# Kernel tuning notes

Measured on AMD Instinct MI355X. Metric: run time of the kernel, lower is better.

The kernel has to match this reference:

```python
import math
import jax
import jax.numpy as jnp
from jax import lax

D_MODEL = 2048
BATCH = 32
SEQ = 256
DEPTH = 2
DEC_BATCH = 4
DEC_SEQ = 4096

GRID_W = 64
N_EVEN = (DEPTH + 1) // 2
N_ODD = DEPTH // 2
EPS = 1e-6

D_HY = D_MODEL // 2
HY_EMB = 33
HY_FH = 64
HY_TARGET = 1e-2
HY_FAST = 0.3
HY_SLOW = 1.5

D_RW = D_MODEL // 2
RW_HEAD = 64
RW_H = D_RW // RW_HEAD
RW_W_LORA = 64
RW_A_LORA = 64
RW_G_LORA = 128
RW_GN_EPS = 64e-5
RW_IN = 3 * D_RW + 2 * RW_W_LORA + 2 * RW_A_LORA + RW_G_LORA
EV_IN = 3 * D_HY + RW_IN

GLA_H = 4
GLA_DK = D_MODEL // 2
GLA_DV = D_MODEL
GLA_HK = GLA_DK // GLA_H
GLA_HV = GLA_DV // GLA_H
GLA_GK_RANK = 16
GLA_GATE_NORM = 16.0
GLA_CHUNK = 64
OD_IN = 2 * GLA_DK + 2 * GLA_DV + 2 * GLA_GK_RANK

D_FF = 5632


def rms_norm(x, g, eps=EPS):
    xf = x.astype(jnp.float32)
    y = xf * lax.rsqrt(jnp.mean(jnp.square(xf), axis=-1, keepdims=True) + eps)
    return (y * g.astype(jnp.float32)).astype(x.dtype)


def adaln(cond, w, b):
    mod = (jax.nn.silu(cond) @ w + b)[:, None, :]
    return jnp.split(mod, 6, axis=-1)


def modulate(h, shift, scale):
    return h * (1 + scale) + shift


def neighbour_mean(x):
    xp = jnp.pad(x, ((0, 0), (1, 1), (0, 0)))
    return 0.5 * (xp[:, :-2] + xp[:, 2:])


def conv1d_centred(x, w, b):
    xp = jnp.pad(x, ((0, 0), (1, 1), (0, 0)))
    return xp[:, :-2] * w[0] + xp[:, 1:-1] * w[1] + xp[:, 2:] * w[2] + b


def dwconv_grid(x, w, rows, cols):
    B, L, C = x.shape
    gp = jnp.pad(x.reshape(B, rows, cols, C), ((0, 0), (1, 1), (1, 1), (0, 0)))
    y = sum(gp[:, i:i + rows, j:j + cols] * w[i, j] for i in range(3) for j in range(3))
    return y.reshape(B, L, C)


def hyena_filter(L, w1, b1, w2, b2, w3, freq):
    f32 = jnp.float32
    pos = jnp.arange(L, dtype=f32)[:, None]
    t = pos / max(L - 1, 1)
    bands = (HY_EMB - 1) // 2
    fb = jnp.linspace(1e-4, bands - 1, bands, dtype=f32)
    ang = (2.0 * math.pi / L) * pos * fb
    z = jnp.concatenate([t, jnp.cos(ang), -jnp.sin(ang)], axis=-1)
    h = jnp.sin(freq[0].astype(f32) * (z @ w1.astype(f32) + b1.astype(f32)))
    h = jnp.sin(freq[1].astype(f32) * (h @ w2.astype(f32) + b2.astype(f32)))
    h = (h @ w3.astype(f32)).reshape(L, 2, D_HY)
    deltas = jnp.abs(jnp.linspace(math.log(HY_TARGET) / HY_SLOW, math.log(HY_TARGET) / HY_FAST, D_HY, dtype=f32))
    h = h * jnp.exp(-t[:, :, None] * deltas)
    filt = jnp.concatenate([h[:, 0], jnp.zeros((1, D_HY), f32), jnp.flip(h[1:, 1], axis=0)], axis=0)
    return filt / jnp.sum(jnp.abs(filt), axis=0, keepdims=True)


def fft_long_conv(u, filt, bias):
    L = u.shape[1]
    uf = u.astype(jnp.float32)
    y = jnp.fft.irfft(jnp.fft.rfft(uf, n=2 * L, axis=1) * jnp.fft.rfft(filt, n=2 * L, axis=0)[None], n=2 * L, axis=1)[:, :L]
    return (y + uf * bias.astype(jnp.float32)).astype(u.dtype)


def hyena_mixer(P, short_w, short_b, w1, b1, w2, b2, w3, freq, bias):
    L = P.shape[1]
    x0, x1, v = jnp.split(conv1d_centred(P, short_w, short_b), 3, axis=-1)
    filt = hyena_filter(L, w1, b1, w2, b2, w3, freq)
    return x0 * fft_long_conv(x1 * v, filt, bias)


def rwkv7_scan(S0, r, w, k, v, kk, a):
    def step(S, inp):
        r_t, w_t, k_t, v_t, kk_t, a_t = inp
        sa = jnp.einsum('bhvk,bhk->bhv', S, -kk_t)
        S = S * w_t[:, :, None, :] + sa[..., None] * (kk_t * a_t)[:, :, None, :] + v_t[..., None] * k_t[:, :, None, :]
        return S, jnp.einsum('bhvk,bhk->bhv', S, r_t)
    xs = tuple(jnp.moveaxis(t, 1, 0) for t in (r, w, k, v, kk, a))
    S, ys = lax.scan(step, S0.astype(jnp.float32), xs)
    return S, jnp.moveaxis(ys, 0, 1)


def rwkv7_mixer(P, S0, mu, w0, w2, a0, a2, g2, k_k, k_a, r_k, ln_w, ln_b):
    f32 = jnp.float32
    B, L, _ = P.shape
    P = P + mu * (neighbour_mean(P) - P)
    r, k, v, wd, ad, gd = jnp.split(P, [D_RW, 2 * D_RW, 3 * D_RW, 3 * D_RW + 2 * RW_W_LORA, 3 * D_RW + 2 * RW_W_LORA + 2 * RW_A_LORA], axis=-1)
    wd = wd.reshape(B, L, 2, RW_W_LORA)
    ad = ad.reshape(B, L, 2, RW_A_LORA)
    w_log = -jax.nn.softplus(-(w0 + jnp.einsum('bldr,drc->bldc', jnp.tanh(wd), w2)).astype(f32)) - 0.5
    decay = jnp.exp(-jnp.exp(w_log))
    a = jax.nn.sigmoid((a0 + jnp.einsum('bldr,drc->bldc', ad, a2)).astype(f32))
    g = jax.nn.sigmoid(gd) @ g2

    def heads(t):
        return t.astype(f32).reshape(t.shape[:-1] + (RW_H, RW_HEAD))

    r_h, v_h = heads(r), heads(v)
    kk = heads(k * k_k)
    kk = kk * lax.rsqrt(jnp.sum(kk * kk, axis=-1, keepdims=True) + 1e-12)
    k_dir = heads(k[:, :, None, :] * (1 + (a - 1) * k_a))
    decay_h, a_h = heads(decay), heads(a)

    def flip(t):
        return jnp.flip(t, axis=1)

    S_f, y_f = rwkv7_scan(S0[:, 0], r_h, decay_h[:, :, 0], k_dir[:, :, 0], v_h, kk, a_h[:, :, 0])
    S_b, y_b = rwkv7_scan(S0[:, 1], flip(r_h), flip(decay_h[:, :, 1]), flip(k_dir[:, :, 1]), flip(v_h), flip(kk), flip(a_h[:, :, 1]))
    y = y_f + flip(y_b)
    mean = jnp.mean(y, axis=-1, keepdims=True)
    var = jnp.var(y, axis=-1, keepdims=True)
    y = ((y - mean) * lax.rsqrt(var + RW_GN_EPS)).reshape(B, L, D_RW) * ln_w + ln_b
    bonus = jnp.einsum('blhn,bldhn,hn->blh', r_h, k_dir, r_k.astype(f32))[..., None] * v_h
    out = (y + bonus.reshape(B, L, D_RW)) * g
    return out.astype(P.dtype), jnp.stack([S_f, S_b], axis=1).astype(P.dtype)


def gla_chunked(q, k, v, lg, S0):
    f32 = jnp.float32
    B, L, H, K = q.shape
    V = v.shape[-1]
    C = GLA_CHUNK
    n = L // C

    def chunks(t):
        return t.astype(f32).reshape(B, n, C, H, t.shape[-1])

    qc, kc, vc, lgc = chunks(q), chunks(k), chunks(v), chunks(lg)
    b = jnp.cumsum(lgc, axis=2)
    b_ref = b[:, :, C // 2 - 1:C // 2]
    scores = jnp.einsum('bnthk,bnshk->bnhts', qc * jnp.exp(b - b_ref), kc * jnp.exp(b_ref - b))
    causal = jnp.tril(jnp.ones((C, C), dtype=bool))
    scores = jnp.where(causal, scores, 0.0)
    o_intra = jnp.einsum('bnhts,bnshv->bnthv', scores, vc)
    b_last = b[:, :, -1:]
    q_dec = qc * jnp.exp(b)
    k_dec = kc * jnp.exp(b_last - b)
    chunk_decay = jnp.exp(b_last[:, :, 0])

    def step(S, inp):
        q_t, k_t, v_t, d_t = inp
        o = jnp.einsum('bthk,bhkv->bthv', q_t, S)
        S = S * d_t[..., None] + jnp.einsum('bthk,bthv->bhkv', k_t, v_t)
        return S, o

    xs = tuple(jnp.moveaxis(t, 1, 0) for t in (q_dec, k_dec, vc, chunk_decay))
    S, o_inter = lax.scan(step, S0.astype(f32), xs)
    o = o_intra + jnp.moveaxis(o_inter, 0, 1)
    return S, o.reshape(B, L, H, V)


def gla_mixer(P, S0, gk2, gk_b, norm_w):
    f32 = jnp.float32
    B, L, _ = P.shape
    q, k, v, g, gkd = jnp.split(P, [GLA_DK, 2 * GLA_DK, 2 * GLA_DK + GLA_DV, 2 * GLA_DK + 2 * GLA_DV], axis=-1)
    gkd = gkd.reshape(B, L, 2, GLA_GK_RANK)
    lg = jax.nn.log_sigmoid((jnp.einsum('bldr,drk->bldk', gkd, gk2) + gk_b).astype(f32)) / GLA_GATE_NORM
    qh = q.reshape(B, L, GLA_H, GLA_HK) * (GLA_HK ** -0.5)
    kh = k.reshape(B, L, GLA_H, GLA_HK)
    vh = v.reshape(B, L, GLA_H, GLA_HV)
    lgh = lg.reshape(B, L, 2, GLA_H, GLA_HK)

    def flip(t):
        return jnp.flip(t, axis=1)

    S_f, o_f = gla_chunked(qh, kh, vh, lgh[:, :, 0], S0[:, 0])
    S_b, o_b = gla_chunked(flip(qh), flip(kh), flip(vh), flip(lgh[:, :, 1]), S0[:, 1])
    o = o_f + flip(o_b)
    o = o * lax.rsqrt(jnp.mean(o * o, axis=-1, keepdims=True) + EPS) * norm_w.astype(f32)
    out = o.reshape(B, L, GLA_DV) * jax.nn.silu(g.astype(f32))
    return out.astype(P.dtype), jnp.stack([S_f, S_b], axis=1).astype(P.dtype)


def channel_mixer(h, w_up, conv_w, w_down, rows, cols):
    u_gate, u_val = jnp.split(h @ w_up, 2, axis=-1)
    return (jax.nn.silu(dwconv_grid(u_gate, conv_w, rows, cols)) * u_val) @ w_down


def residual_block(x, mods, grid, S0, mixer, g_mix, g_ffn, w_up, conv_w, w_down):
    sh1, sc1, gt1, sh2, sc2, gt2 = mods
    y, S = mixer(modulate(rms_norm(x, g_mix), sh1, sc1), S0)
    x = x + gt1 * y
    h = modulate(rms_norm(x, g_ffn), sh2, sc2)
    x = x + gt2 * channel_mixer(h, w_up, conv_w, w_down, grid[0], grid[1])
    return x, S


def setup_inputs(seed: int = 0) -> dict:
    key = jax.random.key(seed)
    ks = iter(jax.random.split(key, 64))
    f32 = jnp.float32
    D = D_MODEL

    def nrm(shape, scale):
        return scale * jax.random.normal(next(ks), shape, f32)

    def near_one(shape):
        return 1.0 + nrm(shape, 0.05)

    def unif(shape, lo, hi):
        return jax.random.uniform(next(ks), shape, f32, lo, hi)

    return {
        'x_prompt': nrm((BATCH, SEQ, D), 1.0),
        'x_sample': nrm((DEC_BATCH, DEC_SEQ, D), 1.0),
        'state_rwkv': nrm((DEC_BATCH, N_EVEN, 2, RW_H, RW_HEAD, RW_HEAD), 0.5),
        'state_gla': nrm((DEC_BATCH, N_ODD, 2, GLA_H, GLA_HK, GLA_HV), 0.5),
        'c': nrm((DEC_BATCH, D), 1.0),
        'c_ctx': nrm((D,), 1.0),
        'w_ada': nrm((DEPTH, D, 6 * D), 0.5 * D ** -0.5),
        'b_ada': nrm((DEPTH, 6 * D), 0.02),
        'norm_mix': near_one((DEPTH, D)),
        'norm_ffn': near_one((DEPTH, D)),
        'ffn_w_up': nrm((DEPTH, D, 2 * D_FF), D ** -0.5),
        'ffn_conv': nrm((DEPTH, 3, 3, D_FF), 1.0 / 3.0),
        'ffn_w_down': nrm((DEPTH, D_FF, D), D_FF ** -0.5),
        'norm_final': near_one((D,)),
        'ev_w_in': nrm((N_EVEN, D, EV_IN), D ** -0.5),
        'ev_w_out': nrm((N_EVEN, D_HY + D_RW, D), (D_HY + D_RW) ** -0.5),
        'hy_short_w': nrm((N_EVEN, 3, 3 * D_HY), 3 ** -0.5),
        'hy_short_b': nrm((N_EVEN, 3 * D_HY), 0.02),
        'hy_w1': nrm((N_EVEN, HY_EMB, HY_FH), HY_EMB ** -0.5),
        'hy_b1': nrm((N_EVEN, HY_FH), 0.1),
        'hy_w2': nrm((N_EVEN, HY_FH, HY_FH), HY_FH ** -0.5),
        'hy_b2': nrm((N_EVEN, HY_FH), 0.1),
        'hy_w3': nrm((N_EVEN, HY_FH, 2 * D_HY), HY_FH ** -0.5),
# ... rest of the reference not shown
```

## Files before the change

kernel.hip:

```cpp
#include <hip/hip_runtime.h>
#include <hip/hip_cooperative_groups.h>
#include <cstdio>
namespace cg = cooperative_groups;

#define DEV __device__ __forceinline__
#define LAS __attribute__((address_space(3)))
typedef unsigned short u16;
typedef short bf16x8 __attribute__((ext_vector_type(8)));
typedef float f32x4 __attribute__((ext_vector_type(4)));
typedef float f32x16 __attribute__((ext_vector_type(16)));
typedef unsigned u32x2 __attribute__((ext_vector_type(2)));
typedef unsigned u32x4 __attribute__((ext_vector_type(4)));

constexpr int NTOK = 24576, NTP = 8192, DM = 2048;
constexpr int LDP0 = 6656, LDP1 = 6400, LDU = 11264, DFF = 5632;
constexpr size_t OFF_WIN = 0, OFF_WOUT = 27262976, OFF_WUP = 35651584, OFF_WDN = OFF_WUP + 46137344;
constexpr size_t OFF_A = 104857600, OFF_BIG = 205520896;
constexpr size_t OFF_P = OFF_BIG, OFF_RW = OFF_BIG + 327155712, OFF_UT = OFF_RW + 201326592, OFF_GS = OFF_UT + 50331648, OFF_GP = OFF_GS + 16777216;
constexpr size_t OFF_U = OFF_BIG, OFF_OF = OFF_BIG + 314572800, OFF_OB = OFF_OF + 100663296, OFF_DB = OFF_OB + 100663296;
constexpr size_t OFF_SMALL = OFF_BIG + 600000000, SMALL_BYTES = 491520 + 8192;
constexpr size_t XCD_BAR_BYTES = 3456 * 4;
constexpr size_t OFF_LW = OFF_SMALL + SMALL_BYTES + 256 + XCD_BAR_BYTES;
constexpr size_t OFF_G2T = OFF_LW + 524288;
constexpr size_t WS_NEED = OFF_G2T + 262144;
// ... 378 lines not shown
    for (int i = tid * 8; i < 2 * L; i += 4096) { const u32x4 w = *(const u32x4*)(G + i); *(u32x4*)(gL + i) = w;
        const unsigned nx = (i + 8 < 2 * L) ? (unsigned)G[i + 8] : 0u;
        u32x4 sft; sft.x = (w.x >> 16) | (w.y << 16); sft.y = (w.y >> 16) | (w.z << 16); sft.z = (w.z >> 16) | (w.w << 16); sft.w = (w.w >> 16) | (nx << 16);
        *(u32x4*)(gS + i) = sft; }
    __syncthreads();
    const int ntile = (NB * (L >> 5)) >> 5;
    const int npair = sample ? 8 : 8; const bool two = sample;
    const int r = lane & 31, half = lane >> 5;
    {
        const int ct0 = two ? 2 * wid : wid;
        const int colA = ct0 * 32 + r, colB = colA + 32;
        const int bA = colA & (NB - 1), iA = colA >> lgNB, bB = colB & (NB - 1), iB = colB >> lgNB; const int tA = iA * 32, tB = iB * 32;
        const int i_lo = (ct0 * 32) >> lgNB, i_hi = ((two ? ct0 + 1 : ct0) * 32 + 31) >> lgNB;
        const int d_lo = 32 * i_lo - (L - 16), d_hi = 32 * i_hi;
        f32x16 accA, accB;
#pragma unroll
        for (int j = 0; j < 16; ++j) { accA[j] = 0.f; accB[j] = 0.f; }
        const u16* ubA = uL + bA * LP + 8 * half; const u16* ubB = uL + bB * LP + 8 * half;
        const u16* gsel = (r & 1) ? gS : gL;
        const int qb = (L - r + 8 * half) & ~1;
        for (int dl = d_lo; dl <= d_hi; dl += 16) {
            const unsigned* gq = (const unsigned*)(gsel + (qb - dl));
            u32x4 aw; aw.x = gq[0]; aw.y = gq[1]; aw.z = gq[2]; aw.w = gq[3];
            const bf16x8 a = __builtin_bit_cast(bf16x8, aw);
            const int sA = tA - dl, sB = tB - dl;
            bf16x8 bvA = (bf16x8){0, 0, 0, 0, 0, 0, 0, 0}, bvB = bvA;
            if (sA >= 0 && sA <= L - 16) bvA = *(const bf16x8*)(ubA + sA);
            accA = __builtin_amdgcn_mfma_f32_32x32x16_bf16(a, bvA, accA, 0, 0, 0);
            if (two) { if (sB >= 0 && sB <= L - 16) bvB = *(const bf16x8*)(ubB + sB);
                accB = __builtin_amdgcn_mfma_f32_32x32x16_bf16(a, bvB, accB, 0, 0, 0); }
        }
#pragma unroll
        for (int g = 0; g < 4; ++g) { u32x2 w; w.x = pk(accA[4 * g], accA[4 * g + 1]); w.y = pk(accA[4 * g + 2], accA[4 * g + 3]);
            *(u32x2*)(uT + (size_t)bA * L + tA + 8 * g + 4 * half) = w; }
        if (two) {
#pragma unroll
            for (int g = 0; g < 4; ++g) { u32x2 w; w.x = pk(accB[4 * g], accB[4 * g + 1]); w.y = pk(accB[4 * g + 2], accB[4 * g + 3]);
                *(u32x2*)(uT + (size_t)bB * L + tB + 8 * g + 4 * half) = w; } }
    }
    (void)ntile; (void)npair;
    __syncthreads();
}

DEV void rwkv_lora_tile(const Params& p, int tile, unsigned char* shm) {
    const int tid = tidx(), wid = tid >> 6, lane = tid & 63, l15 = lane & 15, quad = lane >> 4; const int tok0 = tile * 32;
    const u16* P = (const u16*)(p.ws + OFF_P); u16* RW = (u16*)(p.ws + OFF_RW); const u16* LW = (const u16*)(p.ws + OFF_LW);
    u16* Ain = (u16*)shm;
    u16* Ol = (u16*)(shm + 18432);
    for (int i = tid; i < 32 * 256; i += 512) { const int tk = i >> 8, cc = i & 255; const int tok = tok0 + tk; int t, L; tok_tl(tok, t, L);
        const u16* pp = P + (size_t)tok * LDP0 + 6144 + cc; float x = bf2f(*pp); const float xm = t > 0 ? bf2f(pp[-LDP0]) : 0.f; const float xp = t < L - 1 ? bf2f(pp[LDP0]) : 0.f;
        const float mu = p.in[25][3072 + cc]; x = x + mu * (0.5f * (xm + xp) - x); if (cc < 128) x = tanhf(x);
        Ain[((cc >> 6) * 32 + tk) * 72 + (cc & 63)] = f2bf(x); }
    __syncthreads();
#pragma unroll 1
    for (int mi = 0; mi < 4; ++mi) {
        const float* bias = (mi < 2 ? p.in[26] : p.in[28]) + (mi & 1) * 1024;
        const float osc = mi < 2 ? 0.6065306597f : 1.f;
        bf16x8 af[2][2];
#pragma unroll
        for (int tt = 0; tt < 2; ++tt)
#pragma unroll
            for (int ks = 0; ks < 2; ++ks) af[tt][ks] = *(const bf16x8*)(Ain + (mi * 32 + tt * 16 + l15) * 72 + ks * 32 + quad * 8);
#pragma unroll 2
        for (int q = 0; q < 8; ++q) { const int nt = wid * 8 + q; const int n = nt * 16 + l15;
            const bf16x8 b0 = *(const bf16x8*)(LW + ((size_t)mi * 1024 + n) * 64 + quad * 8), b1 = *(const bf16x8*)(LW + ((size_t)mi * 1024 + n) * 64 + 32 + quad * 8);
            const float bs = bias[n];
#pragma unroll
            for (int tt = 0; tt < 2; ++tt) { f32x4 acc = (f32x4){0.f, 0.f, 0.f, 0.f}; acc = mfma16(af[tt][0], b0, acc); acc = mfma16(af[tt][1], b1, acc);
#pragma unroll
                for (int r = 0; r < 4; ++r) Ol[(tt * 16 + quad * 4 + r) * 1032 + n] = f2bf(osc * sigm(acc[r] + bs)); } }
        __syncthreads();
#pragma unroll
        for (int i = 0; i < 8; ++i) { const int piece = tid + 512 * i; const int tk = piece >> 7, c8 = (piece & 127) * 8;
            *(u32x4*)(RW + (size_t)(tok0 + tk) * 4096 + mi * 1024 + c8) = *(const u32x4*)(Ol + tk * 1032 + c8); }
        __syncthreads();
    }
}
DEV float mixf(float c, float m, float q, float mu) { return c + mu * (0.5f * (m + q) - c); }
DEV void rwkv_scan_task(const Params& p, int task, float* sm) {
    const bool sample = task < 128; const int tt_ = sample ? task : task - 128;
    const int b = tt_ >> 5, h = (tt_ >> 1) & 15, dir = tt_ & 1;
    const int L = sample ? 4096 : 256; const int tok0 = sample ? NTP + b * 4096 : b * 256;
    const int tid = tidx(), wid = tid >> 6, lane = tid & 63;
    const int row = wid * 8 + (lane >> 3), kl = lane & 7;
    float S[8];
    const size_t soff = ((((size_t)b * 2 + dir) * 16 + h) * 64 + row) * 64 + kl * 8;
    if (sample) { const float4 a = *(const float4*)(p.in[2] + soff), c = *(const float4*)(p.in[2] + soff + 4);
        S[0] = a.x; S[1] = a.y; S[2] = a.z; S[3] = a.w; S[4] = c.x; S[5] = c.y; S[6] = c.z; S[7] = c.w; }
    else {
#pragma unroll
        for (int i = 0; i < 8; ++i) S[i] = 0.f; }
    float* vec = sm; float* vvs = sm + 10240; float* yb = vvs + 2048;
    const int ptt = tid >> 4, pk4 = (tid & 15) * 4; const int ch = h * 64 + pk4;
    const float4 mur = *(const float4*)(p.in[25] + ch), muk = *(const float4*)(p.in[25] + 1024 + ch), muv = *(const float4*)(p.in[25] + 2048 + ch);
    const float4 kkw = *(const float4*)(p.in[31] + ch), kaw = *(const float4*)(p.in[32] + ch);
    const float murA[4] = {mur.x, mur.y, mur.z, mur.w}, mukA[4] = {muk.x, muk.y, muk.z, muk.w}, muvA[4] = {muv.x, muv.y, muv.z, muv.w};
    const float kkwA[4] = {kkw.x, kkw.y, kkw.z, kkw.w}, kawA[4] = {kaw.x, kaw.y, kaw.z, kaw.w};
    const u16* P = (const u16*)(p.ws + OFF_P); const u16* RW = (const u16*)(p.ws + OFF_RW);
    u16* Y = (u16*)(p.out + OUT_GLAST) + (dir ? (size_t)NTOK * 1024 : 0);
    for (int c0 = 0; c0 < L; c0 += 32) {
        { const int t = dir ? (L - 1 - (c0 + ptt)) : (c0 + ptt); const size_t tok = (size_t)tok0 + t;
            const u16* pr = P + tok * LDP0 + 3072 + ch;
            float rc[4], kc[4], vc[4], rm[4], km[4], vm[4], rp[4], kp[4], vp[4], ee[4], aa[4];
            unpack4(*(const u32x2*)(pr), rc); unpack4(*(const u32x2*)(pr + 1024), kc); unpack4(*(const u32x2*)(pr + 2048), vc);
            if (t > 0) { unpack4(*(const u32x2*)(pr - LDP0), rm); unpack4(*(const u32x2*)(pr - LDP0 + 1024), km); unpack4(*(const u32x2*)(pr - LDP0 + 2048), vm); }
            else { for (int i = 0; i < 4; ++i) { rm[i] = 0.f; km[i] = 0.f; vm[i] = 0.f; } }
            if (t < L - 1) { unpack4(*(const u32x2*)(pr + LDP0), rp); unpack4(*(const u32x2*)(pr + LDP0 + 1024), kp); unpack4(*(const u32x2*)(pr + LDP0 + 2048), vp); }
            else { for (int i = 0; i < 4; ++i) { rp[i] = 0.f; kp[i] = 0.f; vp[i] = 0.f; } }
            unpack4(*(const u32x2*)(RW + tok * 4096 + dir * 1024 + ch), ee); unpack4(*(const u32x2*)(RW + tok * 4096 + (2 + dir) * 1024 + ch), aa);
            float r4[4], k4[4], v4[4], kr[4]; float ss = 0.f;
#pragma unroll
            for (int i = 0; i < 4; ++i) { r4[i] = mixf(rc[i], rm[i], rp[i], murA[i]); k4[i] = mixf(kc[i], km[i], kp[i], mukA[i]); v4[i] = mixf(vc[i], vm[i], vp[i], muvA[i]);
                kr[i] = k4[i] * kkwA[i]; ss += kr[i] * kr[i]; }
            ss = sum16(ss); const float inv = rsqrtf(ss + 1e-12f);
            float4 okk, ow, okka, okd, orr, ov;
            float tkk[4], tw[4], tkka[4], tkd[4];
#pragma unroll
            for (int i = 0; i < 4; ++i) { tkk[i] = kr[i] * inv; tw[i] = __expf(-ee[i]); tkka[i] = tkk[i] * aa[i]; tkd[i] = k4[i] * (1.f + (aa[i] - 1.f) * kawA[i]); }
            okk = make_float4(tkk[0], tkk[1], tkk[2], tkk[3]); ow = make_float4(tw[0], tw[1], tw[2], tw[3]); okka = make_float4(tkka[0], tkka[1], tkka[2], tkka[3]);
            okd = make_float4(tkd[0], tkd[1], tkd[2], tkd[3]); orr = make_float4(r4[0], r4[1], r4[2], r4[3]); ov = make_float4(v4[0], v4[1], v4[2], v4[3]);
            float* vj = vec + ptt * 320 + pk4;
            *(float4*)(vj) = okk; *(float4*)(vj + 64) = ow; *(float4*)(vj + 128) = okka; *(float4*)(vj + 192) = okd; *(float4*)(vj + 256) = orr;
            *(float4*)(vvs + ptt * 64 + pk4) = ov; }
        __syncthreads();
        for (int j = 0; j < 32; ++j) {
            const float* vj = vec + j * 320 + kl * 8;
            const float4 a0 = *(const float4*)(vj), a1 = *(const float4*)(vj + 4);
            const float4 w0 = *(const float4*)(vj + 64), w1 = *(const float4*)(vj + 68);
            const float4 b0 = *(const float4*)(vj + 128), b1 = *(const float4*)(vj + 132);
            const float4 d0 = *(const float4*)(vj + 192), d1 = *(const float4*)(vj + 196);
            const float4 r0 = *(const float4*)(vj + 256), r1 = *(const float4*)(vj + 260);
            const float vr = vvs[j * 64 + row];
            float sa = S[0] * a0.x + S[1] * a0.y + S[2] * a0.z + S[3] * a0.w + S[4] * a1.x + S[5] * a1.y + S[6] * a1.z + S[7] * a1.w;
            sa = -sum8(sa);
            S[0] = S[0] * w0.x + sa * b0.x + vr * d0.x; S[1] = S[1] * w0.y + sa * b0.y + vr * d0.y; S[2] = S[2] * w0.z + sa * b0.z + vr * d0.z; S[3] = S[3] * w0.w + sa * b0.w + vr * d0.w;
            S[4] = S[4] * w1.x + sa * b1.x + vr * d1.x; S[5] = S[5] * w1.y + sa * b1.y + vr * d1.y; S[6] = S[6] * w1.z + sa * b1.z + vr * d1.z; S[7] = S[7] * w1.w + sa * b1.w + vr * d1.w;
            float y = S[0] * r0.x + S[1] * r0.y + S[2] * r0.z + S[3] * r0.w + S[4] * r1.x + S[5] * r1.y + S[6] * r1.z + S[7] * r1.w;
            y = sum8(y);
            if (kl == 0) yb[j * 64 + row] = y;
        }
        __syncthreads();
        { const int t = dir ? (L - 1 - (c0 + ptt)) : (c0 + ptt);
            const float4 yv = *(const float4*)(yb + ptt * 64 + pk4); u32x2 w; w.x = pk(yv.x, yv.y); w.y = pk(yv.z, yv.w);
            *(u32x2*)(Y + ((size_t)tok0 + t) * 1024 + ch) = w; }
    }
    if (!sample) { float* so = p.out + OUT_RWST + soff;
        *(float4*)(so) = make_float4(S[0], S[1], S[2], S[3]); *(float4*)(so + 4) = make_float4(S[4], S[5], S[6], S[7]); }
    __syncthreads();
}
DEV void rwkv_post_tile(const Params& p, int tile, float* sm) {
    const int tid = tidx(); const int tok0 = tile * 16;
    const u16* P = (const u16*)(p.ws + OFF_P); const u16* RW = (const u16*)(p.ws + OFF_RW); u16* ycat = (u16*)(p.ws + OFF_A);
    const u16* YF = (const u16*)(p.out + OUT_GLAST); const u16* YB = YF + (size_t)NTOK * 1024;
    float* Gf = sm + 2048;
    for (int i = tid; i < 16 * 128; i += 512) { const int tk = i >> 7, r = i & 127; const int tok = tok0 + tk; int t, L; tok_tl(tok, t, L);
        const u16* pp = P + (size_t)tok * LDP0 + 6400 + r; const float x = bf2f(*pp); const float xm = t > 0 ? bf2f(pp[-LDP0]) : 0.f; const float xp = t < L - 1 ? bf2f(pp[LDP0]) : 0.f;
        sm[i] = sigm(mixf(x, xm, xp, p.in[25][3328 + r])); }
    __syncthreads();
    { float g0[16], g1[16];
#pragma unroll
        for (int k = 0; k < 16; ++k) { g0[k] = 0.f; g1[k] = 0.f; }
        const float* g2 = p.in[30];
        for (int r = 0; r < 128; r += 4) {
            float wa[4], wb[4];
#pragma unroll
            for (int q = 0; q < 4; ++q) { wa[q] = g2[(r + q) * 1024 + tid]; wb[q] = g2[(r + q) * 1024 + 512 + tid]; }
#pragma unroll
            for (int k = 0; k < 16; ++k) { const float4 s4 = *(const float4*)(sm + k * 128 + r);
                g0[k] += s4.x * wa[0] + s4.y * wa[1] + s4.z * wa[2] + s4.w * wa[3]; g1[k] += s4.x * wb[0] + s4.y * wb[1] + s4.z * wb[2] + s4.w * wb[3]; } }
#pragma unroll
        for (int k = 0; k < 16; ++k) { Gf[k * 1024 + tid] = g0[k]; Gf[k * 1024 + 512 + tid] = g1[k]; } }
    __syncthreads();
    const int c8 = (tid & 127) * 8;
    float mur[8], muk[8], muv[8], ka[8], rk[8], lw[8], lb[8];
#pragma unroll
    for (int i = 0; i < 8; ++i) { mur[i] = p.in[25][c8 + i]; muk[i] = p.in[25][1024 + c8 + i]; muv[i] = p.in[25][2048 + c8 + i]; ka[i] = p.in[32][c8 + i]; rk[i] = p.in[33][c8 + i]; lw[i] = p.in[34][c8 + i]; lb[i] = p.in[35][c8 + i]; }
#pragma unroll 1
    for (int it = 0; it < 4; ++it) { const int tk = (tid >> 7) + 4 * it; const int tok = tok0 + tk; int t, L; tok_tl(tok, t, L);
        const u16* pr = P + (size_t)tok * LDP0 + 3072 + c8; const bool hm = t > 0, hp = t < L - 1;
        float rc[8], rm[8], rp[8], kc[8], km[8], kp[8], vc[8], vm[8], vp[8], a0[8], a1[8], yf[8], yb[8], gg[8];
        unpack8(*(const u32x4*)pr, rc); unpack8(*(const u32x4*)(pr + 1024), kc); unpack8(*(const u32x4*)(pr + 2048), vc);
        if (hm) { const u16* pm = P + (size_t)(tok - 1) * LDP0 + 3072 + c8; unpack8(*(const u32x4*)(pm), rm); unpack8(*(const u32x4*)(pm + 1024), km); unpack8(*(const u32x4*)(pm + 2048), vm); }
        else { for (int i = 0; i < 8; ++i) { rm[i] = 0.f; km[i] = 0.f; vm[i] = 0.f; } }
        if (hp) { unpack8(*(const u32x4*)(pr + LDP0), rp); unpack8(*(const u32x4*)(pr + LDP0 + 1024), kp); unpack8(*(const u32x4*)(pr + LDP0 + 2048), vp); }
        else { for (int i = 0; i < 8; ++i) { rp[i] = 0.f; kp[i] = 0.f; vp[i] = 0.f; } }
        unpack8(*(const u32x4*)(RW + (size_t)tok * 4096 + 2048 + c8), a0); unpack8(*(const u32x4*)(RW + (size_t)tok * 4096 + 3072 + c8), a1);
        unpack8(*(const u32x4*)(YF + (size_t)tok * 1024 + c8), yf); unpack8(*(const u32x4*)(YB + (size_t)tok * 1024 + c8), yb);
        { const float4 ga = *(const float4*)(Gf + tk * 1024 + c8), gb = *(const float4*)(Gf + tk * 1024 + c8 + 4); gg[0] = ga.x; gg[1] = ga.y; gg[2] = ga.z; gg[3] = ga.w; gg[4] = gb.x; gg[5] = gb.y; gg[6] = gb.z; gg[7] = gb.w; }
        float y[8], v_[8]; float bon = 0.f, sy = 0.f;
#pragma unroll
        for (int i = 0; i < 8; ++i) { const float r_ = mixf(rc[i], rm[i], rp[i], mur[i]), k_ = mixf(kc[i], km[i], kp[i], muk[i]); v_[i] = mixf(vc[i], vm[i], vp[i], muv[i]);
            bon += r_ * k_ * (2.f + (a0[i] + a1[i] - 2.f) * ka[i]) * rk[i]; y[i] = yf[i] + yb[i]; sy += y[i]; }
        bon = sum8(bon); const float mean = sum8(sy) * (1.f / 64.f);
        float sv = 0.f;
#pragma unroll
        for (int i = 0; i < 8; ++i) { y[i] -= mean; sv += y[i] * y[i]; }
        const float rstd = rsqrtf(sum8(sv) * (1.f / 64.f) + 64e-5f);
        float o[8];
#pragma unroll
        for (int i = 0; i < 8; ++i) o[i] = (y[i] * rstd * lw[i] + lb[i] + bon * v_[i]) * gg[i];
        u32x4 w; w.x = pk(o[0], o[1]); w.y = pk(o[2], o[3]); w.z = pk(o[4], o[5]); w.w = pk(o[6], o[7]);
        *(u32x4*)(ycat + (size_t)tok * DM + 1024 + c8) = w; }
    __syncthreads();
}

DEV float logsig(float x) { return fminf(x, 0.f) - __logf(1.f + __expf(-fabsf(x))); }
DEV void gla_intra_task(const Params& p, int task, unsigned char* shm) {
    const int tid = tidx(), wid = tid >> 6, lane = tid & 63, l15 = lane & 15, quad = lane >> 4;
    const int cidx = task >> 2, h = task & 3; const int tok0 = cidx * 64;
    u16* P = (u16*)(p.ws + OFF_P); u16* QB = (u16*)(p.ws + OFF_A); float* Dbuf = (float*)(p.ws + OFF_DB);
    u16* qi = (u16*)shm; u16* ki = qi + 64 * 264; u16* vl = (u16*)shm; u16* Pl = (u16*)(shm + 67584); float* gl = (float*)(shm + 76800); float* tot = (float*)(shm + 84992);
    for (int i = tid; i < 2048; i += 512) { const int tl = i >> 5, c = i & 31; gl[i] = bf2f(P[(size_t)(tok0 + tl) * LDP1 + 6144 + c]); }
    __syncthreads();
    const int k = tid & 255, jh = tid >> 8;
#pragma unroll 1
    for (int dd = 0; dd < 2; ++dd) { const int dir = 1 - dd;
        float g2r[16];
#pragma unroll
        for (int r = 0; r < 16; ++r) g2r[r] = p.in[38][(size_t)(dir * 16 + r) * 1024 + h * 256 + k];
        const float gb = p.in[39][dir * 1024 + h * 256 + k];
        float bl[32]; float run = 0.f;
#pragma unroll
        for (int jj = 0; jj < 32; ++jj) { const int j = jh * 32 + jj; const int tl = dir ? 63 - j : j; const float* gr = gl + tl * 32 + dir * 16;
            float x = gb;
#pragma unroll
            for (int r = 0; r < 16; r += 4) { const float4 g4 = *(const float4*)(gr + r); x += g4.x * g2r[r] + g4.y * g2r[r + 1] + g4.z * g2r[r + 2] + g4.w * g2r[r + 3]; }
            run += logsig(x) * 0.0625f; bl[jj] = run; }
        tot[jh * 256 + k] = run;
        __syncthreads();
        const float t0v = tot[k], t1v = tot[256 + k]; const float off = jh ? t0v : 0.f; const float bref = t0v, blast = t0v + t1v;
// ... 223 lines not shown
#pragma unroll
        for (unsigned j = 0; j < 16; ++j) { const unsigned c = xb_ld(&bar[XB_XCNT(j)]); sum += c; cnt += (c > 0u) ? 1u : 0u; mine = (j == x) ? c : mine; }
        if (sum == G) break;
        __builtin_amdgcn_s_sleep(1);
        if ((++sp & 255u) == 0u) { if (xb_ld(&bar[XB_TMO])) break; if (sp > XB_SPIN_CAP) { atomicAdd(&bar[XB_TMO], 1u); break; } }
    }
    nloc = mine > 0u ? mine : 1u; nx = cnt > 0u ? cnt : 1u;
}
DEV void xcd_barrier(const XcdBarrier& b) {
    asm volatile("s_waitcnt vmcnt(0)" ::: "memory");
    __syncthreads();
    if (threadIdx.x == 0) {
        unsigned* bar = b.bar;
        __builtin_amdgcn_s_waitcnt(0);
        unsigned nloc = b.st[0], nx = b.st[1];
        if (nloc == 0u) { xcd_barrier_complete(bar, b.x, nloc, nx); b.st[0] = nloc; b.st[1] = nx; }
        const unsigned old = xb_add(&bar[XB_XSUB(b.x)], 1u);
        const unsigned gen = old / nloc;
        if (old + 1u == (gen + 1u) * nloc) {
            __builtin_amdgcn_fence(__ATOMIC_RELEASE, "agent");
            asm volatile("s_waitcnt vmcnt(0)" ::: "memory");
            const unsigned og = xb_add(&bar[XB_TOP], 1u);
            const unsigned tg = og / nx;
            if (og + 1u == (tg + 1u) * nx) xb_add(&bar[XB_TOPGEN], 1u);
            else XB_SPIN(xb_ld(&bar[XB_TOPGEN]) == tg, bar);
            __builtin_amdgcn_fence(__ATOMIC_ACQUIRE, "agent");
            xb_add(&bar[XB_XGEN(b.x)], 1u);
            asm volatile("s_waitcnt vmcnt(0)" ::: "memory");
        } else {
            XB_SPIN(xb_ld(&bar[XB_XGEN(b.x)]) == gen, bar);
            __builtin_amdgcn_fence(__ATOMIC_ACQUIRE, "agent");
            asm volatile("s_waitcnt vmcnt(0)" ::: "memory");
        }
    }
    __syncthreads();
}

__global__ void __launch_bounds__(512, 2) mega(Params p0) {
    extern __shared__ __attribute__((aligned(16))) unsigned char shm[];
    cg::grid_group grid = cg::this_grid();
    __shared__ uint4 xb_words;
    if (threadIdx.x == 0) xb_words = make_uint4(0u, 0u, 0u, 0u);
    __syncthreads();
    (void)xcd_barrier_post((unsigned*)(p0.ws + OFF_SMALL + SMALL_BYTES + 256), (volatile LAS unsigned*)&xb_words);
#define XBAR() do { XcdBarrier xb_; xb_.bar = (unsigned*)(launder(p0).ws + OFF_SMALL + SMALL_BYTES + 256); xb_.x = xb_xcc_id(); xb_.st = (volatile LAS unsigned*)&xb_words; xcd_barrier(xb_); } while (0)
    float* sm = (float*)shm;
    const int G = (int)gridDim.x, B = (int)blockIdx.x;

#ifndef SK_PREP
    phase_prep(launder(p0), shm);
#ifdef PROBE_MISC
    __syncthreads(); phase_prep(launder(p0), shm);
#endif
#endif
    grid.sync();
    phase_reduce(launder(p0));
    XBAR();
#pragma unroll 1
    for (int layer = 0; layer < 2; ++layer) {
#ifndef SK_NORM
        phase_norm(launder(p0), layer, 0, shm);
#ifdef PROBE_MISC
        __syncthreads(); phase_norm(launder(p0), layer, 0, shm);
#endif
#endif
        XBAR();
        { const Params p = launder(p0); const u16* A = (const u16*)(p.ws + OFF_A); pg8::EpiBf16 E; E.O = (u16*)(p.ws + OFF_P); E.ldc = layer ? LDP1 : LDP0;
#if !defined(SK_GEMM) && !defined(SK_GBF)
            run_gemm(shm, A, DM, (const u16*)(p.ws + OFF_WIN), DM, layer ? LDP1 : LDP0, DM, E);
#ifdef PROBE_GEMM
            __syncthreads(); run_gemm(shm, A, DM, (const u16*)(p.ws + OFF_WIN), DM, layer ? LDP1 : LDP0, DM, E);
#endif
#endif
        }
        XBAR();
        if (layer == 0) {
#ifndef SK_PRE
            { const Params p = launder(p0); for (int t = B; t < 6144 + 768; t += G) { if (t < 6144) hy_pre_tile(p, t, sm); else rwkv_lora_tile(p, t - 6144, shm); } }
#ifdef PROBE_MISC
            { const Params p = launder(p0); for (int t = B; t < 6144 + 768; t += G) { if (t < 6144) hy_pre_tile(p, t, sm); else rwkv_lora_tile(p, t - 6144, shm); } }
#endif
#endif
            XBAR();
#ifndef SK_RSCAN
            { const Params p = launder(p0);
            if (B < 128) rwkv_scan_task(p, B, sm);
            else if (G > 128) { for (int j = B - 128; j < 1024; j += G - 128) rwkv_scan_task(p, 128 + j, sm); }
            if (G <= 128) { for (int j = B; j < 1024; j += G) rwkv_scan_task(p, 128 + j, sm); }
#ifdef PROBE_RSCAN
            if (B < 128) rwkv_scan_task(p, B, sm);
            else if (G > 128) { for (int j = B - 128; j < 1024; j += G - 128) rwkv_scan_task(p, 128 + j, sm); }
#endif
            }
#endif
#ifndef SK_HCONV
            { const Params p = launder(p0); unsigned* ctr = (unsigned*)(p.ws + OFF_SMALL + SMALL_BYTES);
                for (;;) { if (tidx() == 0) *(volatile unsigned*)shm = atomicAdd(ctr, 1u); __syncthreads(); const unsigned t = *(volatile unsigned*)shm; __syncthreads(); if (t >= 2048u) break; hyconv_task(p, (int)t, shm); } }
#endif
            XBAR();
#ifndef SK_POST
            { const Params p = launder(p0); for (int t = B; t < 6144 + 1536; t += G) { if (t < 6144) hy_post_tile(p, t, sm); else rwkv_post_tile(p, t - 6144, sm); } }
#ifdef PROBE_MISC
            { const Params p = launder(p0); for (int t = B; t < 6144 + 1536; t += G) { if (t < 6144) hy_post_tile(p, t, sm); else rwkv_post_tile(p, t - 6144, sm); } }
#endif
#endif
            XBAR();
        } else {
#ifndef SK_GLA
            { const Params p = launder(p0); for (int t = B; t < 1536; t += G) gla_intra_task(p, t, shm); }
            XBAR();
            { const Params p = launder(p0); for (int t = B; t < 256 + 2048; t += G) gla_inter_task(p, t, shm); }
#endif
            XBAR();
#ifndef SK_GLAP
            phase_gla_post(launder(p0));
#ifdef PROBE_MISC
            phase_gla_post(launder(p0));
#endif
#endif
            XBAR();
        }
        { const Params p = launder(p0); const u16* A = (const u16*)(p.ws + OFF_A); const float* mods = (const float*)(p.ws + OFF_SMALL); pg8::EpiRes E; E.X = p.out; E.gm = mods + (size_t)layer * 5 * 12288 + 2 * 2048; E.gb = p.in[7] + layer * 12288 + 2 * 2048;
#if !defined(SK_GEMM) && !defined(SK_GRES)
            run_gemm(shm, A, DM, (const u16*)(p.ws + OFF_WOUT), DM, DM, DM, E);
#endif
        }
        XBAR();
#ifndef SK_NORM
        phase_norm(launder(p0), layer, 1, shm);
#ifdef PROBE_MISC
        __syncthreads(); phase_norm(launder(p0), layer, 1, shm);
#endif
#endif
        XBAR();
        { const Params p = launder(p0); const u16* A = (const u16*)(p.ws + OFF_A); pg8::EpiBf16 E; E.O = (u16*)(p.ws + OFF_U); E.ldc = LDU;
#if !defined(SK_GEMM) && !defined(SK_GBF)
            run_gemm(shm, A, DM, (const u16*)(p.ws + OFF_WUP), DM, LDU, DM, E);
#ifdef PROBE_GEMM
            __syncthreads(); run_gemm(shm, A, DM, (const u16*)(p.ws + OFF_WUP), DM, LDU, DM, E);
#endif
#endif
        }
        XBAR();
#ifndef SK_GATE
        phase_ffn_gate(launder(p0), layer);
#endif
        XBAR();
        { const Params p = launder(p0); const float* mods = (const float*)(p.ws + OFF_SMALL); pg8::EpiRes E; E.X = p.out; E.gm = mods + (size_t)layer * 5 * 12288 + 5 * 2048; E.gb = p.in[7] + layer * 12288 + 5 * 2048;
#if !defined(SK_GEMM) && !defined(SK_GRES)
            run_gemm(shm, (const u16*)(p.ws + OFF_U) + DFF, LDU, (const u16*)(p.ws + OFF_WDN), DFF, DM, DFF, E);
#endif
        }
        XBAR();
    }
    phase_final_norm(launder(p0));
}

extern "C" void kernel_launch(void* const* d_in, const int* in_sizes, int n_in, void* d_out, int out_size, void* d_ws, size_t ws_size, hipStream_t stream) {
    constexpr size_t kDynLds = 131072;
    static int grid_blocks = 0;
    if (!grid_blocks) {
        int dev = 0, cus = 0, per_cu = 0;
        hipGetDevice(&dev);
        hipDeviceGetAttribute(&cus, hipDeviceAttributeMultiprocessorCount, dev);
        hipFuncSetAttribute((const void*)mega, hipFuncAttributeMaxDynamicSharedMemorySize, (int)kDynLds);
        hipOccupancyMaxActiveBlocksPerMultiprocessor(&per_cu, mega, 512, kDynLds);
        if (per_cu < 1) per_cu = 1;
        grid_blocks = cus * per_cu;
        if (grid_blocks > 256) grid_blocks = 256;
    }
    if (ws_size < WS_NEED || n_in < 41) { fprintf(stderr, "workspace too small: %zu < %zu\n", ws_size, WS_NEED); return; }
    Params p{};
    for (int i = 0; i < 41; ++i) p.in[i] = (const float*)d_in[i];
    p.out = (float*)d_out; p.ws = (unsigned char*)d_ws;
    hipMemsetAsync((unsigned char*)d_ws + OFF_SMALL + SMALL_BYTES, 0, 256 + XCD_BAR_BYTES, stream);
    void* args[] = {&p};
    hipError_t e = hipLaunchCooperativeKernel((const void*)mega, dim3(grid_blocks), dim3(512), args, kDynLds, stream);
    if (e != hipSuccess) fprintf(stderr, "cooperative launch failed: %s (grid %d)\n", hipGetErrorString(e), grid_blocks);
}
```

Measured before the change: 9.540 ms.

## Warp-specialize RWKV scan with double-buffered prep and merge scheduling with Hyena conv

```diff
diff --git a/kernel.hip b/kernel.hip
--- a/kernel.hip
+++ b/kernel.hip
@@ -484,70 +484,88 @@
     const int b = tt_ >> 5, h = (tt_ >> 1) & 15, dir = tt_ & 1;
     const int L = sample ? 4096 : 256; const int tok0 = sample ? NTP + b * 4096 : b * 256;
     const int tid = tidx(), wid = tid >> 6, lane = tid & 63;
-    const int row = wid * 8 + (lane >> 3), kl = lane & 7;
-    float S[8];
-    const size_t soff = ((((size_t)b * 2 + dir) * 16 + h) * 64 + row) * 64 + kl * 8;
-    if (sample) { const float4 a = *(const float4*)(p.in[2] + soff), c = *(const float4*)(p.in[2] + soff + 4);
-        S[0] = a.x; S[1] = a.y; S[2] = a.z; S[3] = a.w; S[4] = c.x; S[5] = c.y; S[6] = c.z; S[7] = c.w; }
+    const int kl = lane & 7;
+    const int row2 = (wid & 3) * 16 + (lane >> 3) * 2;
+    float S[8], T[8];
+    const size_t so2 = ((((size_t)b * 2 + dir) * 16 + h) * 64 + row2) * 64 + kl * 8;
+    if (sample) {
+        const float4 a = *(const float4*)(p.in[2] + so2), c = *(const float4*)(p.in[2] + so2 + 4), d = *(const float4*)(p.in[2] + so2 + 64), e = *(const float4*)(p.in[2] + so2 + 68);
+        S[0] = a.x; S[1] = a.y; S[2] = a.z; S[3] = a.w; S[4] = c.x; S[5] = c.y; S[6] = c.z; S[7] = c.w;
+        T[0] = d.x; T[1] = d.y; T[2] = d.z; T[3] = d.w; T[4] = e.x; T[5] = e.y; T[6] = e.z; T[7] = e.w; }
     else {
 #pragma unroll
-        for (int i = 0; i < 8; ++i) S[i] = 0.f; }
-    float* vec = sm; float* vvs = sm + 10240; float* yb = vvs + 2048;
-    const int ptt = tid >> 4, pk4 = (tid & 15) * 4; const int ch = h * 64 + pk4;
+        for (int i = 0; i < 8; ++i) { S[i] = 0.f; T[i] = 0.f; } }
+    const int pk4 = (tid & 15) * 4; const int ch = h * 64 + pk4; const int plt = (tid & 255) >> 4;
     const float4 mur = *(const float4*)(p.in[25] + ch), muk = *(const float4*)(p.in[25] + 1024 + ch), muv = *(const float4*)(p.in[25] + 2048 + ch);
     const float4 kkw = *(const float4*)(p.in[31] + ch), kaw = *(const float4*)(p.in[32] + ch);
     const float murA[4] = {mur.x, mur.y, mur.z, mur.w}, mukA[4] = {muk.x, muk.y, muk.z, muk.w}, muvA[4] = {muv.x, muv.y, muv.z, muv.w};
     const float kkwA[4] = {kkw.x, kkw.y, kkw.z, kkw.w}, kawA[4] = {kaw.x, kaw.y, kaw.z, kaw.w};
     const u16* P = (const u16*)(p.ws + OFF_P); const u16* RW = (const u16*)(p.ws + OFF_RW);
     u16* Y = (u16*)(p.out + OUT_GLAST) + (dir ? (size_t)NTOK * 1024 : 0);
-    for (int c0 = 0; c0 < L; c0 += 32) {
-        { const int t = dir ? (L - 1 - (c0 + ptt)) : (c0 + ptt); const size_t tok = (size_t)tok0 + t;
-            const u16* pr = P + tok * LDP0 + 3072 + ch;
-            float rc[4], kc[4], vc[4], rm[4], km[4], vm[4], rp[4], kp[4], vp[4], ee[4], aa[4];
-            unpack4(*(const u32x2*)(pr), rc); unpack4(*(const u32x2*)(pr + 1024), kc); unpack4(*(const u32x2*)(pr + 2048), vc);
-            if (t > 0) { unpack4(*(const u32x2*)(pr - LDP0), rm); unpack4(*(const u32x2*)(pr - LDP0 + 1024), km); unpack4(*(const u32x2*)(pr - LDP0 + 2048), vm); }
-            else { for (int i = 0; i < 4; ++i) { rm[i] = 0.f; km[i] = 0.f; vm[i] = 0.f; } }
-            if (t < L - 1) { unpack4(*(const u32x2*)(pr + LDP0), rp); unpack4(*(const u32x2*)(pr + LDP0 + 1024), kp); unpack4(*(const u32x2*)(pr + LDP0 + 2048), vp); }
-            else { for (int i = 0; i < 4; ++i) { rp[i] = 0.f; kp[i] = 0.f; vp[i] = 0.f; } }
-            unpack4(*(const u32x2*)(RW + tok * 4096 + dir * 1024 + ch), ee); unpack4(*(const u32x2*)(RW + tok * 4096 + (2 + dir) * 1024 + ch), aa);
-            float r4[4], k4[4], v4[4], kr[4]; float ss = 0.f;
-#pragma unroll
-            for (int i = 0; i < 4; ++i) { r4[i] = mixf(rc[i], rm[i], rp[i], murA[i]); k4[i] = mixf(kc[i], km[i], kp[i], mukA[i]); v4[i] = mixf(vc[i], vm[i], vp[i], muvA[i]);
-                kr[i] = k4[i] * kkwA[i]; ss += kr[i] * kr[i]; }
-            ss = sum16(ss); const float inv = rsqrtf(ss + 1e-12f);
-            float4 okk, ow, okka, okd, orr, ov;
-            float tkk[4], tw[4], tkka[4], tkd[4];
-#pragma unroll
-            for (int i = 0; i < 4; ++i) { tkk[i] = kr[i] * inv; tw[i] = __expf(-ee[i]); tkka[i] = tkk[i] * aa[i]; tkd[i] = k4[i] * (1.f + (aa[i] - 1.f) * kawA[i]); }
-            okk = make_float4(tkk[0], tkk[1], tkk[2], tkk[3]); ow = make_float4(tw[0], tw[1], tw[2], tw[3]); okka = make_float4(tkka[0], tkka[1], tkka[2], tkka[3]);
-            okd = make_float4(tkd[0], tkd[1], tkd[2], tkd[3]); orr = make_float4(r4[0], r4[1], r4[2], r4[3]); ov = make_float4(v4[0], v4[1], v4[2], v4[3]);
-            float* vj = vec + ptt * 320 + pk4;
-            *(float4*)(vj) = okk; *(float4*)(vj + 64) = ow; *(float4*)(vj + 128) = okka; *(float4*)(vj + 192) = okd; *(float4*)(vj + 256) = orr;
-            *(float4*)(vvs + ptt * 64 + pk4) = ov; }
-        __syncthreads();
-        for (int j = 0; j < 32; ++j) {
-            const float* vj = vec + j * 320 + kl * 8;
-            const float4 a0 = *(const float4*)(vj), a1 = *(const float4*)(vj + 4);
-            const float4 w0 = *(const float4*)(vj + 64), w1 = *(const float4*)(vj + 68);
-            const float4 b0 = *(const float4*)(vj + 128), b1 = *(const float4*)(vj + 132);
-            const float4 d0 = *(const float4*)(vj + 192), d1 = *(const float4*)(vj + 196);
-            const float4 r0 = *(const float4*)(vj + 256), r1 = *(const float4*)(vj + 260);
-            const float vr = vvs[j * 64 + row];
-            float sa = S[0] * a0.x + S[1] * a0.y + S[2] * a0.z + S[3] * a0.w + S[4] * a1.x + S[5] * a1.y + S[6] * a1.z + S[7] * a1.w;
-            sa = -sum8(sa);
-            S[0] = S[0] * w0.x + sa * b0.x + vr * d0.x; S[1] = S[1] * w0.y + sa * b0.y + vr * d0.y; S[2] = S[2] * w0.z + sa * b0.z + vr * d0.z; S[3] = S[3] * w0.w + sa * b0.w + vr * d0.w;
-            S[4] = S[4] * w1.x + sa * b1.x + vr * d1.x; S[5] = S[5] * w1.y + sa * b1.y + vr * d1.y; S[6] = S[6] * w1.z + sa * b1.z + vr * d1.z; S[7] = S[7] * w1.w + sa * b1.w + vr * d1.w;
-            float y = S[0] * r0.x + S[1] * r0.y + S[2] * r0.z + S[3] * r0.w + S[4] * r1.x + S[5] * r1.y + S[6] * r1.z + S[7] * r1.w;
-            y = sum8(y);
-            if (kl == 0) yb[j * 64 + row] = y;
+#define RW_PREP(c0_, buf_) do { float* vec_ = sm + (buf_) * 14336; float* vvs_ = vec_ + 10240; \
+        _Pragma("unroll 1") for (int ps = 0; ps < 2; ++ps) { const int ptt = plt + 16 * ps; \
+            const int t = dir ? (L - 1 - ((c0_) + ptt)) : ((c0_) + ptt); const size_t tok = (size_t)tok0 + t; \
+            const u16* pr = P + tok * LDP0 + 3072 + ch; \
+            float rc[4], kc[4], vc[4], rm[4], km[4], vm[4], rp[4], kp[4], vp[4], ee[4], aa[4]; \
+            unpack4(*(const u32x2*)(pr), rc); unpack4(*(const u32x2*)(pr + 1024), kc); unpack4(*(const u32x2*)(pr + 2048), vc); \
+            if (t > 0) { const u16* pm = P + (tok - 1) * LDP0 + 3072 + ch; unpack4(*(const u32x2*)(pm), rm); unpack4(*(const u32x2*)(pm + 1024), km); unpack4(*(const u32x2*)(pm + 2048), vm); } \
+            else { for (int i = 0; i < 4; ++i) { rm[i] = 0.f; km[i] = 0.f; vm[i] = 0.f; } } \
+            if (t < L - 1) { unpack4(*(const u32x2*)(pr + LDP0), rp); unpack4(*(const u32x2*)(pr + LDP0 + 1024), kp); unpack4(*(const u32x2*)(pr + LDP0 + 2048), vp); } \
+            else { for (int i = 0; i < 4; ++i) { rp[i] = 0.f; kp[i] = 0.f; vp[i] = 0.f; } } \
+            unpack4(*(const u32x2*)(RW + tok * 4096 + dir * 1024 + ch), ee); unpack4(*(const u32x2*)(RW + tok * 4096 + (2 + dir) * 1024 + ch), aa); \
+            float r4[4], k4[4], v4[4], kr[4]; float ss = 0.f; \
+            _Pragma("unroll") for (int i = 0; i < 4; ++i) { r4[i] = mixf(rc[i], rm[i], rp[i], murA[i]); k4[i] = mixf(kc[i], km[i], kp[i], mukA[i]); v4[i] = mixf(vc[i], vm[i], vp[i], muvA[i]); \
+                kr[i] = k4[i] * kkwA[i]; ss += kr[i] * kr[i]; } \
+            ss = sum16(ss); const float inv = rsqrtf(ss + 1e-12f); \
+            float tkk[4], tw[4], tkka[4], tkd[4]; \
+            _Pragma("unroll") for (int i = 0; i < 4; ++i) { tkk[i] = kr[i] * inv; tw[i] = __expf(-ee[i]); tkka[i] = tkk[i] * aa[i]; tkd[i] = k4[i] * (1.f + (aa[i] - 1.f) * kawA[i]); } \
+            float* vj = vec_ + ptt * 320 + pk4; \
+            *(float4*)(vj) = make_float4(tkk[0], tkk[1], tkk[2], tkk[3]); *(float4*)(vj + 64) = make_float4(tw[0], tw[1], tw[2], tw[3]); *(float4*)(vj + 128) = make_float4(tkka[0], tkka[1], tkka[2], tkka[3]); \
+            *(float4*)(vj + 192) = make_float4(tkd[0], tkd[1], tkd[2], tkd[3]); *(float4*)(vj + 256) = make_float4(r4[0], r4[1], r4[2], r4[3]); \
+            *(float4*)(vvs_ + ptt * 64 + pk4) = make_float4(v4[0], v4[1], v4[2], v4[3]); } } while (0)
+#define RW_YOUT(c0_, buf_) do { const float* yb_ = sm + (buf_) * 14336 + 12288; \
+        _Pragma("unroll 1") for (int ps = 0; ps < 2; ++ps) { const int ptt = plt + 16 * ps; const int t = dir ? (L - 1 - ((c0_) + ptt)) : ((c0_) + ptt); \
+            const float4 yv = *(const float4*)(yb_ + ptt * 64 + pk4); u32x2 w; w.x = pk(yv.x, yv.y); w.y = pk(yv.z, yv.w); \
+            *(u32x2*)(Y + ((size_t)tok0 + t) * 1024 + ch) = w; } } while (0)
+    const int nchunk = L >> 5;
+    if (wid >= 4) RW_PREP(0, 0);
+    __syncthreads();
+#pragma unroll 1
+    for (int c = 0; c < nchunk; ++c) {
+        if (wid < 4) {
+            const float* vec = sm + (c & 1) * 14336; const float* vvs = vec + 10240; float* yb = sm + (c & 1) * 14336 + 12288;
+            for (int j = 0; j < 32; ++j) {
+                const float* vj = vec + j * 320 + kl * 8;
+                const float4 a0 = *(const float4*)(vj), a1 = *(const float4*)(vj + 4);
+                const float4 w0 = *(const float4*)(vj + 64), w1 = *(const float4*)(vj + 68);
+                const float4 b0 = *(const float4*)(vj + 128), b1 = *(const float4*)(vj + 132);
+                const float4 d0 = *(const float4*)(vj + 192), d1 = *(const float4*)(vj + 196);
+                const float4 r0 = *(const float4*)(vj + 256), r1 = *(const float4*)(vj + 260);
+                const float2 vr = *(const float2*)(vvs + j * 64 + row2);
+                float sa = S[0] * a0.x + S[1] * a0.y + S[2] * a0.z + S[3] * a0.w + S[4] * a1.x + S[5] * a1.y + S[6] * a1.z + S[7] * a1.w;
+                float sb = T[0] * a0.x + T[1] * a0.y + T[2] * a0.z + T[3] * a0.w + T[4] * a1.x + T[5] * a1.y + T[6] * a1.z + T[7] * a1.w;
+                sa = -sum8(sa); sb = -sum8(sb);
+                S[0] = S[0] * w0.x + sa * b0.x + vr.x * d0.x; S[1] = S[1] * w0.y + sa * b0.y + vr.x * d0.y; S[2] = S[2] * w0.z + sa * b0.z + vr.x * d0.z; S[3] = S[3] * w0.w + sa * b0.w + vr.x * d0.w;
+                S[4] = S[4] * w1.x + sa * b1.x + vr.x * d1.x; S[5] = S[5] * w1.y + sa * b1.y + vr.x * d1.y; S[6] = S[6] * w1.z + sa * b1.z + vr.x * d1.z; S[7] = S[7] * w1.w + sa * b1.w + vr.x * d1.w;
+                T[0] = T[0] * w0.x + sb * b0.x + vr.y * d0.x; T[1] = T[1] * w0.y + sb * b0.y + vr.y * d0.y; T[2] = T[2] * w0.z + sb * b0.z + vr.y * d0.z; T[3] = T[3] * w0.w + sb * b0.w + vr.y * d0.w;
+                T[4] = T[4] * w1.x + sb * b1.x + vr.y * d1.x; T[5] = T[5] * w1.y + sb * b1.y + vr.y * d1.y; T[6] = T[6] * w1.z + sb * b1.z + vr.y * d1.z; T[7] = T[7] * w1.w + sb * b1.w + vr.y * d1.w;
+                float y0 = S[0] * r0.x + S[1] * r0.y + S[2] * r0.z + S[3] * r0.w + S[4] * r1.x + S[5] * r1.y + S[6] * r1.z + S[7] * r1.w;
+                float y1 = T[0] * r0.x + T[1] * r0.y + T[2] * r0.z + T[3] * r0.w + T[4] * r1.x + T[5] * r1.y + T[6] * r1.z + T[7] * r1.w;
+                y0 = sum8(y0); y1 = sum8(y1);
+                if (kl == 0) *(float2*)(yb + j * 64 + row2) = make_float2(y0, y1);
+            }
+        } else {
+            if (c > 0) RW_YOUT((c - 1) * 32, (c - 1) & 1);
+            if (c + 1 < nchunk) RW_PREP((c + 1) * 32, (c + 1) & 1);
         }
         __syncthreads();
-        { const int t = dir ? (L - 1 - (c0 + ptt)) : (c0 + ptt);
-            const float4 yv = *(const float4*)(yb + ptt * 64 + pk4); u32x2 w; w.x = pk(yv.x, yv.y); w.y = pk(yv.z, yv.w);
-            *(u32x2*)(Y + ((size_t)tok0 + t) * 1024 + ch) = w; }
-    }
-    if (!sample) { float* so = p.out + OUT_RWST + soff;
-        *(float4*)(so) = make_float4(S[0], S[1], S[2], S[3]); *(float4*)(so + 4) = make_float4(S[4], S[5], S[6], S[7]); }
+    }
+    if (wid >= 4) RW_YOUT((nchunk - 1) * 32, (nchunk - 1) & 1);
+#undef RW_PREP
+#undef RW_YOUT
+    if (!sample && wid < 4) { float* so = p.out + OUT_RWST + so2;
+        *(float4*)(so) = make_float4(S[0], S[1], S[2], S[3]); *(float4*)(so + 4) = make_float4(S[4], S[5], S[6], S[7]);
+        *(float4*)(so + 64) = make_float4(T[0], T[1], T[2], T[3]); *(float4*)(so + 68) = make_float4(T[4], T[5], T[6], T[7]); }
     __syncthreads();
 }
 DEV void rwkv_post_tile(const Params& p, int tile, float* sm) {
@@ -937,21 +955,11 @@
 #endif
 #endif
             XBAR();
-#ifndef SK_RSCAN
-            { const Params p = launder(p0);
-            if (B < 128) rwkv_scan_task(p, B, sm);
-            else if (G > 128) { for (int j = B - 128; j < 1024; j += G - 128) rwkv_scan_task(p, 128 + j, sm); }
-            if (G <= 128) { for (int j = B; j < 1024; j += G) rwkv_scan_task(p, 128 + j, sm); }
-#ifdef PROBE_RSCAN
-            if (B < 128) rwkv_scan_task(p, B, sm);
-            else if (G > 128) { for (int j = B - 128; j < 1024; j += G - 128) rwkv_scan_task(p, 128 + j, sm); }
-#endif
-            }
-#endif
-#ifndef SK_HCONV
             { const Params p = launder(p0); unsigned* ctr = (unsigned*)(p.ws + OFF_SMALL + SMALL_BYTES);
-                for (;;) { if (tidx() == 0) *(volatile unsigned*)shm = atomicAdd(ctr, 1u); __syncthreads(); const unsigned t = *(volatile unsigned*)shm; __syncthreads(); if (t >= 2048u) break; hyconv_task(p, (int)t, shm); } }
-#endif
+                if (B < 128) rwkv_scan_task(p, B, sm);
+                for (;;) { if (tidx() == 0) *(volatile unsigned*)shm = atomicAdd(ctr, 1u); __syncthreads(); const unsigned t = *(volatile unsigned*)shm; __syncthreads();
+                    if (t >= 1024u + 2048u) break;
+                    if (t < 1024u) rwkv_scan_task(p, 128 + (int)t, sm); else hyconv_task(p, (int)t - 1024, shm); } }
             XBAR();
 #ifndef SK_POST
             { const Params p = launder(p0); for (int t = B; t < 6144 + 1536; t += G) { if (t < 6144) hy_post_tile(p, t, sm); else rwkv_post_tile(p, t - 6144, sm); } }
```

Measured after the change: 9.119 ms. -4.4%, faster.
